# Optimization experiments

Measured on AMD Instinct MI355X. Metric: run time of the kernel, lower is better.

## Reference

```python
import jax, jax.numpy as jnp
from jax import lax

D_MODEL = 2048
BATCH = 1
SEQ = 16384
DEPTH = 1

HEAD_DIM = 128
ROPE_THETA = 10000.0
Q_BLOCK = 128
LN_EPS = 1e-5
DEEPNORM_ALPHA = (2 * DEPTH) ** 0.25
DEEPNORM_BETA = (8 * DEPTH) ** -0.25
FFN_HIDDEN = 256 * ((8 * D_MODEL // 3 + 255) // 256)

NSA_HEADS = 8
NSA_KV_GROUPS = 2
NSA_HPG = NSA_HEADS // NSA_KV_GROUPS
CMP_BLOCK = 32
CMP_STRIDE = 16
CMP_HIDDEN = 2 * HEAD_DIM
SEL_BLOCK = 64
SEL_TOPK = 16
WIN = 512

DIL_PATTERNS = ((128, 1), (512, 4), (2048, 16))
N_DIL = len(DIL_PATTERNS)
DIL_HPG = 4
DIL_HEADS = N_DIL * DIL_HPG

NSA_Q_W = NSA_HEADS * HEAD_DIM
NSA_KV_W = NSA_KV_GROUPS * HEAD_DIM
NSA_GATE_W = NSA_HEADS * 3
DIL_W = DIL_HEADS * HEAD_DIM
IN_SIZES = (NSA_Q_W, NSA_KV_W, NSA_KV_W, NSA_KV_W, NSA_KV_W, NSA_KV_W, NSA_KV_W, NSA_GATE_W,
            DIL_W, DIL_W, DIL_W, D_MODEL, D_MODEL)
IN_WIDTH = sum(IN_SIZES)
BRANCH_A_W = NSA_HEADS * HEAD_DIM
BRANCH_B_W = DIL_HPG * HEAD_DIM


def _layer_norm(x, g, b):
    xf = x.astype(jnp.float32)
    mu = jnp.mean(xf, -1, keepdims=True)
    var = jnp.mean(jnp.square(xf - mu), -1, keepdims=True)
    y = (xf - mu) * lax.rsqrt(var + LN_EPS) * g.astype(jnp.float32) + b.astype(jnp.float32)
    return y.astype(x.dtype)


def _swiglu(x, w_gate, w_up, w_down):
    return (jax.nn.silu(x @ w_gate) * (x @ w_up)) @ w_down


def _rope(x):
    s = x.shape[-2]
    inv = ROPE_THETA ** (-jnp.arange(0, HEAD_DIM, 2, dtype=jnp.float32) / HEAD_DIM)
    ang = jnp.arange(s, dtype=jnp.float32)[:, None] * inv[None, :]
    cos, sin = jnp.cos(ang), jnp.sin(ang)
    x1, x2 = jnp.split(x.astype(jnp.float32), 2, axis=-1)
    return jnp.concatenate([x1 * cos - x2 * sin, x2 * cos + x1 * sin], -1).astype(x.dtype)


def _masked_softmax(s, mask):
    s = jnp.where(mask, s, -jnp.inf)
    m = jnp.max(s, -1, keepdims=True)
    m = jnp.where(jnp.isfinite(m), m, 0.0)
    e = jnp.exp(s - m)
    d = jnp.sum(e, -1, keepdims=True)
    return e / jnp.where(d > 0, d, 1.0)


def _compress(t, pos, w1, w2):
    s = t.shape[2]
    n_cmp = (s - CMP_BLOCK) // CMP_STRIDE + 1
    idx = jnp.arange(n_cmp)[:, None] * CMP_STRIDE + jnp.arange(CMP_BLOCK)[None, :]
    blk = t[:, :, idx] + pos.astype(t.dtype)
    blk = blk.reshape(blk.shape[:3] + (CMP_BLOCK * HEAD_DIM,))
    return jax.nn.gelu(blk @ w1) @ w2


def _nsa(q, k_cmp, v_cmp, k_slc, v_slc, k_win, v_win, gate_logits,
         ck_pos, ck_w1, ck_w2, cv_pos, cv_w1, cv_w2):
    b, _, s, _ = q.shape
    G, HPG, dh = NSA_KV_GROUPS, NSA_HPG, HEAD_DIM
    scale = dh ** -0.5
    q_plain = q.reshape(b, G, HPG, s, dh)
    q_rot = _rope(q).reshape(b, G, HPG, s, dh)
    kc = _compress(k_cmp, ck_pos, ck_w1, ck_w2)
    vc = _compress(v_cmp, cv_pos, cv_w1, cv_w2)
    n_cmp = kc.shape[2]
    n_sel = s // SEL_BLOCK
    top = min(SEL_TOPK, n_sel)
    cmp_end = jnp.arange(n_cmp) * CMP_STRIDE + CMP_BLOCK - 1
    c0 = jnp.arange(n_cmp) * CMP_STRIDE
    s0 = jnp.arange(n_sel) * SEL_BLOCK
    overlap = jnp.clip(jnp.minimum(c0[:, None] + CMP_BLOCK, s0[None, :] + SEL_BLOCK)
                       - jnp.maximum(c0[:, None], s0[None, :]), 0)
    cmp_to_sel = overlap.astype(jnp.float32) / CMP_STRIDE
    ks = _rope(k_slc).reshape(b, G, n_sel, SEL_BLOCK, dh)
    vs = v_slc.reshape(b, G, n_sel, SEL_BLOCK, dh)
    pad = ((0, 0), (0, 0), (WIN, 0), (0, 0))
    kw = jnp.pad(_rope(k_win), pad)
    vw = jnp.pad(v_win, pad)
    gates = jax.nn.sigmoid(gate_logits.astype(jnp.float32)).reshape(b, s, G, HPG, 3).transpose(0, 2, 3, 1, 4)
    bi = jnp.arange(b)[:, None, None, None]
    gi = jnp.arange(G)[None, :, None, None]
    blk_id = jnp.arange(n_sel)

    def block(i):
        start = i * Q_BLOCK
        t = start + jnp.arange(Q_BLOCK)
        qc = lax.dynamic_slice_in_dim(q_plain, start, Q_BLOCK, axis=3)
        qr = lax.dynamic_slice_in_dim(q_rot, start, Q_BLOCK, axis=3)
        sc = jnp.einsum('bghqd,bgnd->bghqn', qc, kc).astype(jnp.float32) * scale
        pc = _masked_softmax(sc, cmp_end[None, :] <= t[:, None])
        o_cmp = jnp.einsum('bghqn,bgnd->bghqd', pc.astype(vc.dtype), vc)
        imp = jnp.einsum('bghqn,nj->bgqj', pc, cmp_to_sel)
        cur = t // SEL_BLOCK
        valid = blk_id[None, :] <= cur[:, None]
        forced = (blk_id[None, :] == 0) | (blk_id[None, :] == cur[:, None]) | (blk_id[None, :] == cur[:, None] - 1)
        imp = jnp.where(valid, jnp.where(forced, jnp.inf, imp), -jnp.inf)
        _, top_idx = lax.top_k(imp, top)
        k_sel = ks[bi, gi, top_idx].reshape(b, G, Q_BLOCK, top * SEL_BLOCK, dh)
        v_sel = vs[bi, gi, top_idx].reshape(b, G, Q_BLOCK, top * SEL_BLOCK, dh)
        kpos = (top_idx[..., None] * SEL_BLOCK + jnp.arange(SEL_BLOCK)).reshape(b, G, Q_BLOCK, top * SEL_BLOCK)
        sel_mask = kpos <= t[:, None]
        ssl = jnp.einsum('bghqd,bgqkd->bghqk', qr, k_sel).astype(jnp.float32) * scale
        ps = _masked_softmax(ssl, sel_mask[:, :, None])
        o_slc = jnp.einsum('bghqk,bgqkd->bghqd', ps.astype(v_sel.dtype), v_sel)
        kwb = lax.dynamic_slice_in_dim(kw, start, Q_BLOCK + WIN, axis=2)
        vwb = lax.dynamic_slice_in_dim(vw, start, Q_BLOCK + WIN, axis=2)
        wpos = start - WIN + jnp.arange(Q_BLOCK + WIN)
        wmask = (wpos[None, :] >= 0) & (wpos[None, :] <= t[:, None]) & (wpos[None, :] > t[:, None] - WIN)
        sw = jnp.einsum('bghqd,bgkd->bghqk', qr, kwb).astype(jnp.float32) * scale
        pw = _masked_softmax(sw, wmask)
        o_win = jnp.einsum('bghqk,bgkd->bghqd', pw.astype(vwb.dtype), vwb)
        g = lax.dynamic_slice_in_dim(gates, start, Q_BLOCK, axis=3)
        o = g[..., 0:1] * o_cmp + g[..., 1:2] * o_slc + g[..., 2:3] * o_win
        return o.astype(q.dtype)

    out = lax.map(block, jnp.arange(s // Q_BLOCK))
    return out.transpose(1, 0, 4, 2, 3, 5).reshape(b, s, NSA_HEADS * dh)


def _dilated(q, k, v):
    b, _, s, dh = q.shape
    scale = dh ** -0.5
    qg = q.reshape(b, N_DIL, DIL_HPG, s, dh)
    kg = k.reshape(b, N_DIL, DIL_HPG, s, dh)
    vg = v.reshape(b, N_DIL, DIL_HPG, s, dh)

    def block(i):
        start = i * Q_BLOCK
        t = start + jnp.arange(Q_BLOCK)
        qb = lax.dynamic_slice_in_dim(qg, start, Q_BLOCK, axis=3)
        outs, lses = [], []
        for gidx, (win, dil) in enumerate(DIL_PATTERNS):
            n_keys = win // dil + 1
            kpos = t[:, None] - dil * jnp.arange(n_keys)[None, :]
            idx = jnp.maximum(kpos, 0)
            kk = kg[:, gidx][:, :, idx]
            vv = vg[:, gidx][:, :, idx]
            sc = jnp.einsum('bhqd,bhqkd->bhqk', qb[:, gidx], kk).astype(jnp.float32) * scale
            sc = jnp.where(kpos >= 0, sc, -jnp.inf)
            lse = jax.nn.logsumexp(sc, axis=-1)
            p = jnp.exp(sc - lse[..., None])
            outs.append(jnp.einsum('bhqk,bhqkd->bhqd', p.astype(vv.dtype), vv).astype(jnp.float32))
            lses.append(lse)
        w = jax.nn.softmax(jnp.stack(lses), axis=0)
        o = jnp.sum(w[..., None] * jnp.stack(outs), axis=0)
        return o.astype(q.dtype)

    out = lax.map(block, jnp.arange(s // Q_BLOCK))
    return out.transpose(1, 0, 3, 2, 4).reshape(b, s, DIL_HPG * dh)


def _mixer(h, w_in, ck_pos, ck_w1, ck_w2, cv_pos, cv_w1, cv_w2, w_branch_a, w_branch_b, w_o):
    b, s, _ = h.shape
    proj = h @ w_in
    points, acc = [], 0
    for size in IN_SIZES[:-1]:
        acc += size
        points.append(acc)
    (q_a, kc, vc, ksl, vsl, kwn, vwn, g_nsa, q_b, k_b, v_b, g_a, g_b) = jnp.split(proj, points, axis=-1)

    def heads(t, n):
        return t.reshape(b, s, n, HEAD_DIM).transpose(0, 2, 1, 3)

    y_a = _nsa(heads(q_a, NSA_HEADS), heads(kc, NSA_KV_GROUPS), heads(vc, NSA_KV_GROUPS),
               heads(ksl, NSA_KV_GROUPS), heads(vsl, NSA_KV_GROUPS), heads(kwn, NSA_KV_GROUPS),
               heads(vwn, NSA_KV_GROUPS), g_nsa, ck_pos, ck_w1, ck_w2, cv_pos, cv_w1, cv_w2) @ w_branch_a
    y_b = _dilated(_rope(heads(q_b, DIL_HEADS)), _rope(heads(k_b, DIL_HEADS)), heads(v_b, DIL_HEADS)) @ w_branch_b
    merged = jax.nn.sigmoid(g_a) * y_a + jax.nn.sigmoid(g_b) * y_b
    return merged @ w_o


def setup_inputs(seed: int = 0) -> dict:
    key = jax.random.key(seed)
    ks = jax.random.split(key, 26)
    L = DEPTH

    def nrm(k, shape, scale):
        return jax.random.normal(k, shape, jnp.float32) * scale

    def gain(k):
        return 1.0 + nrm(k, (L, D_MODEL), 0.02)

    return {
        "x": nrm(ks[0], (BATCH, SEQ, D_MODEL), 1.0),
        "ffn1_w_gate": nrm(ks[1], (L, D_MODEL, FFN_HIDDEN), D_MODEL ** -0.5),
        "ffn1_w_up": nrm(ks[2], (L, D_MODEL, FFN_HIDDEN), D_MODEL ** -0.5),
        "ffn1_w_down": nrm(ks[3], (L, FFN_HIDDEN, D_MODEL), DEEPNORM_BETA * FFN_HIDDEN ** -0.5),
        "ln_ffn1_g": gain(ks[4]),
        "ln_ffn1_b": nrm(ks[5], (L, D_MODEL), 0.02),
        "w_in": nrm(ks[6], (L, D_MODEL, IN_WIDTH), D_MODEL ** -0.5),
        "cmp_k_pos": nrm(ks[7], (L, CMP_BLOCK, HEAD_DIM), 0.1),
        "cmp_k_w1": nrm(ks[8], (L, CMP_BLOCK * HEAD_DIM, CMP_HIDDEN), (CMP_BLOCK * HEAD_DIM) ** -0.5),
        "cmp_k_w2": nrm(ks[9], (L, CMP_HIDDEN, HEAD_DIM), CMP_HIDDEN ** -0.5),
        "cmp_v_pos": nrm(ks[10], (L, CMP_BLOCK, HEAD_DIM), 0.1),
        "cmp_v_w1": nrm(ks[11], (L, CMP_BLOCK * HEAD_DIM, CMP_HIDDEN), (CMP_BLOCK * HEAD_DIM) ** -0.5),
        "cmp_v_w2": nrm(ks[12], (L, CMP_HIDDEN, HEAD_DIM), CMP_HIDDEN ** -0.5),
        "w_branch_a": nrm(ks[13], (L, BRANCH_A_W, D_MODEL), BRANCH_A_W ** -0.5),
        "w_branch_b": nrm(ks[14], (L, BRANCH_B_W, D_MODEL), BRANCH_B_W ** -0.5),
        "w_o": nrm(ks[15], (L, D_MODEL, D_MODEL), DEEPNORM_BETA * D_MODEL ** -0.5),
        "ln_mix_g": gain(ks[16]),
        "ln_mix_b": nrm(ks[17], (L, D_MODEL), 0.02),
        "ffn2_w_gate": nrm(ks[18], (L, D_MODEL, FFN_HIDDEN), D_MODEL ** -0.5),
        "ffn2_w_up": nrm(ks[19], (L, D_MODEL, FFN_HIDDEN), D_MODEL ** -0.5),
        "ffn2_w_down": nrm(ks[20], (L, FFN_HIDDEN, D_MODEL), DEEPNORM_BETA * FFN_HIDDEN ** -0.5),
        "ln_ffn2_g": gain(ks[21]),
        "ln_ffn2_b": nrm(ks[22], (L, D_MODEL), 0.02),
    }
# ... rest of the reference not shown
```

## Files before the change

kernel.hip:

```cpp
#include <hip/hip_runtime.h>
#include <hip/hip_cooperative_groups.h>
#include <cstdio>
#include <cstdint>
#include <cmath>
namespace cg = cooperative_groups;

#define LAS __attribute__((address_space(3)))
typedef unsigned short bf16_t;
typedef short bf16x8 __attribute__((ext_vector_type(8)));
typedef short s16x4 __attribute__((ext_vector_type(4)));
typedef float f32x4 __attribute__((ext_vector_type(4)));
typedef float f32x2 __attribute__((ext_vector_type(2)));
typedef unsigned u32x4 __attribute__((ext_vector_type(4)));
typedef unsigned u32x2 __attribute__((ext_vector_type(2)));

constexpr int S = 16384, DM = 2048, FF = 5632, NGU = 2 * FF, NWIN = 11520, WIN_SRC = 11288, PLD = 7168, NOLD = 1536;
constexpr float ALPHA = 1.189207115002721f;
constexpr float LN_EPS = 1e-5f;
constexpr float SL2 = 0.08838834764831845f * 1.4426950408889634f;
constexpr int PC_QA = 0, PC_KC = 1024, PC_VC = 1280, PC_KSL = 1536, PC_VSL = 1792, PC_KWN = 2048, PC_VWN = 2304, PC_QB = 2560, PC_KB = 4096, PC_VB = 5632;
constexpr size_t MiB = 1u << 20;
constexpr size_t WS_WAB = 1 * MiB, WS_WO = 13 * MiB, WS_CW1K = 21 * MiB, WS_CW1V = 23 * MiB, WS_CW2K = 25 * MiB, WS_CW2V = 25 * MiB + 65536, WS_CBIAS = 25 * MiB + 131072;
constexpr size_t WS_KC = 26 * MiB, WS_VC = 26 * MiB + 524288, WS_GN = 27 * MiB;
constexpr size_t WS_HF = 32 * MiB, WS_HB = 160 * MiB, WS_BIG = 224 * MiB;
constexpr size_t WS_GU = WS_BIG, WS_DN = WS_BIG + 44 * MiB, WS_ACT = WS_BIG + 66 * MiB;
constexpr size_t WS_PROJ = WS_BIG, WS_ROPE = WS_BIG + 224 * MiB;
constexpr size_t WS_WIN = 466 * MiB, WS_NSAOUT = 466 * MiB, WS_END = 514 * MiB;

constexpr int VROW = 288, VBUF_BYTES = 32 * VROW;
constexpr int IMP_LD = 260;
constexpr int OUT_OFF = VBUF_BYTES + 4 * IMP_LD * 4 + 256 + 512;
constexpr int WAVE_LDS = OUT_OFF + 4096;
constexpr int LDS_BYTES = 147456;
static_assert(8 * WAVE_LDS + 16 <= LDS_BYTES && 131072 <= LDS_BYTES, "LDS map");

typedef __bf16 bf16x2_t __attribute__((ext_vector_type(2)));
__device__ __forceinline__ unsigned cvt_pk_bf16(float lo, float hi) { f32x2 v = {lo, hi}; bf16x2_t b = __builtin_convertvector(v, bf16x2_t); return __builtin_bit_cast(unsigned, b); }
__device__ __forceinline__ float bf2f(unsigned short b) { return __uint_as_float(((unsigned)b) << 16); }
__device__ __forceinline__ float bflo(unsigned w) { return __uint_as_float(w << 16); }
__device__ __forceinline__ float bfhi(unsigned w) { return __uint_as_float(w & 0xffff0000u); }
__device__ __forceinline__ float fsigmoid(float x) { return __builtin_amdgcn_rcpf(1.f + __expf(-x)); }
__device__ __forceinline__ float wave_sum(float v) {
#pragma unroll
    for (int o = 1; o < 64; o <<= 1) v += __shfl_xor(v, o);
    return v;
}
__device__ __forceinline__ u32x4 pack8(const f32x4 a, const f32x4 b) { u32x4 w; w.x = cvt_pk_bf16(a[0], a[1]); w.y = cvt_pk_bf16(a[2], a[3]); w.z = cvt_pk_bf16(b[0], b[1]); w.w = cvt_pk_bf16(b[2], b[3]); return w; }

namespace pg8 {
// ... 121 lines not shown
                *(u32x4*)(O + (size_t)(row0 + ai * 128 + m * 16) * FF + col0) = pack8(v[0], v[1]);
            }
    }
};
struct EpiResF32 {
    static constexpr bool PERM = false;
    const float* res; float* out; float a, b;
    __device__ __forceinline__ void operator()(const pg8::Acc& acc, const pg8::Unit& u, int wr, int wc, int fr, int fq) const {
        const int row0 = u.pm * 256 + wr * 64 + fr, col0 = u.pn * 256 + wc * 32 + 4 * fq;
#pragma unroll
        for (int ai = 0; ai < 2; ++ai)
#pragma unroll
            for (int m = 0; m < 4; ++m) {
                const size_t off = (size_t)(row0 + ai * 128 + m * 16) * DM + col0;
#pragma unroll
                for (int bj = 0; bj < 2; ++bj)
#pragma unroll
                    for (int n = 0; n < 2; ++n) { const f32x4 r = *(const f32x4*)(res + off + bj * 128 + n * 16); *(f32x4*)(out + off + bj * 128 + n * 16) = r * a + acc[ai][bj][m][n] * b; }
            }
    }
};
struct EpiWin {
    static constexpr bool PERM = true;
    bf16_t* proj; bf16_t* sigg; bf16_t* gn; const float* cs; const float* sn;
    __device__ __forceinline__ void operator()(const pg8::Acc& acc, const pg8::Unit& u, int wr, int wc, int fr, int fq) const {
        const int tile = u.pn, row0 = u.pm * 256 + wr * 64 + fr, cw = wc * 32 + 8 * fq;
        if (tile < 28) {
            const bool rope = (tile == 6) | (tile == 8) | (tile >= 10 && tile < 22);
            if (!rope) {
#pragma unroll
                for (int ai = 0; ai < 2; ++ai)
#pragma unroll
                    for (int m = 0; m < 4; ++m)
#pragma unroll
                        for (int bj = 0; bj < 2; ++bj)
                            *(u32x4*)(proj + (size_t)(row0 + ai * 128 + m * 16) * PLD + tile * 256 + bj * 128 + cw) = pack8(acc[ai][bj][m][0], acc[ai][bj][m][1]);
            } else {
                const int head = cw >> 6, d = cw & 63;
#pragma unroll
                for (int ai = 0; ai < 2; ++ai)
#pragma unroll
                    for (int m = 0; m < 4; ++m) {
                        const int row = row0 + ai * 128 + m * 16;
                        f32x4 o1[2], o2[2];
#pragma unroll
                        for (int n = 0; n < 2; ++n) {
                            const f32x4 c = *(const f32x4*)(cs + (size_t)row * 64 + d + 4 * n), s = *(const f32x4*)(sn + (size_t)row * 64 + d + 4 * n);
                            const f32x4 x1 = acc[ai][0][m][n], x2 = acc[ai][1][m][n];
                            o1[n] = x1 * c - x2 * s; o2[n] = x2 * c + x1 * s;
                        }
                        bf16_t* p = proj + (size_t)row * PLD + tile * 256 + head * 128 + d;
                        *(u32x4*)p = pack8(o1[0], o1[1]); *(u32x4*)(p + 64) = pack8(o2[0], o2[1]);
                    }
            }
        } else if (tile < 44) {
#pragma unroll
            for (int ai = 0; ai < 2; ++ai)
#pragma unroll
                for (int m = 0; m < 4; ++m)
#pragma unroll
                    for (int bj = 0; bj < 2; ++bj) {
                        f32x4 v[2];
#pragma unroll
                        for (int n = 0; n < 2; ++n)
#pragma unroll
                            for (int e = 0; e < 4; ++e) v[n][e] = fsigmoid(acc[ai][bj][m][n][e]);
                        *(u32x4*)(sigg + (size_t)(row0 + ai * 128 + m * 16) * 4096 + (tile - 28) * 256 + bj * 128 + cw) = pack8(v[0], v[1]);
                    }
        } else {
            if (wc == 0) {
#pragma unroll
                for (int ai = 0; ai < 2; ++ai)
#pragma unroll
                    for (int m = 0; m < 4; ++m) {
                        f32x4 v[2];
// ... 16 lines not shown
        for (int ai = 0; ai < 2; ++ai)
#pragma unroll
            for (int m = 0; m < 4; ++m)
#pragma unroll
                for (int bj = 0; bj < 2; ++bj) {
                    const int row = row0 + ai * 128 + m * 16, col = col0 + bj * 128;
                    const u32x4 gv = *(const u32x4*)(sg + (size_t)row * 4096 + col);
                    u32x4 pv = (u32x4){0u, 0u, 0u, 0u}; if (!FIRST) pv = *(const u32x4*)(O + (size_t)row * DM + col);
                    f32x4 v[2];
#pragma unroll
                    for (int n = 0; n < 2; ++n) {
                        const unsigned g0 = n ? gv.z : gv.x, g1 = n ? gv.w : gv.y, p0 = n ? pv.z : pv.x, p1 = n ? pv.w : pv.y;
                        const f32x4 y = acc[ai][bj][m][n];
                        v[n][0] = bflo(p0) + bflo(g0) * y[0]; v[n][1] = bfhi(p0) + bfhi(g0) * y[1];
                        v[n][2] = bflo(p1) + bflo(g1) * y[2]; v[n][3] = bfhi(p1) + bfhi(g1) * y[3];
                    }
                    *(u32x4*)(O + (size_t)row * DM + col) = pack8(v[0], v[1]);
                }
    }
};

__device__ __forceinline__ void tr_item(const float* W, int ldw, int k0, int scol0, int nvalid, bf16_t* WT, int ldt, int drow0, int dk0, LAS float* scr, int lane) {
    const int c = lane & 31;
#pragma unroll 8
    for (int i = 0; i < 32; ++i) { const int kk = 2 * i + (lane >> 5); scr[kk * 33 + c] = (c < nvalid) ? W[(size_t)(k0 + kk) * ldw + scol0 + c] : 0.f; }
    asm volatile("s_waitcnt lgkmcnt(0)" ::: "memory");
    const int c8 = lane & 7;
#pragma unroll
    for (int j = 0; j < 4; ++j) { const int n = (lane >> 3) + 8 * j; const LAS float* s = scr + (8 * c8) * 33 + n;
        u32x4 o; o.x = cvt_pk_bf16(s[0 * 33], s[1 * 33]); o.y = cvt_pk_bf16(s[2 * 33], s[3 * 33]); o.z = cvt_pk_bf16(s[4 * 33], s[5 * 33]); o.w = cvt_pk_bf16(s[6 * 33], s[7 * 33]);
        *(u32x4*)(WT + (size_t)(drow0 + n) * ldt + dk0 + 8 * c8) = o; }
    asm volatile("s_waitcnt lgkmcnt(0)" ::: "memory");
}
__device__ __forceinline__ int win_src_col(int r) {
    if (r >= WIN_SRC) return -1;
    if (r >= 11264) return 2560 + (r - 11264);
    const int tile = r >> 8; int j = r & 255;
    const bool rope = (tile == 6) | (tile == 8) | (tile >= 10 && tile < 22);
    if (rope) { const int q = j >> 6, d = j & 63; j = (q & 1) * 128 + (q >> 1) * 64 + d; }
    const int c = tile * 256 + j;
    return c < 2560 ? c : c + 24;
}
__device__ __forceinline__ void conv_ffn(const float* Wg, const float* Wu, const float* Wd, bf16_t* GU, bf16_t* DN, LAS float* scr, int gw, int ngw, int lane) {
    constexpr int I_G = 32 * 176;
    for (int it = gw; it < 2 * I_G; it += ngw) { const int which = it / I_G, r = it % I_G, kb = r / 176, nb = r % 176, c0 = nb * 32;
        tr_item(which ? Wu : Wg, FF, kb * 64, c0, 32, GU, DM, 256 * (c0 >> 7) + (c0 & 127) + which * 128, kb * 64, scr, lane); }
    for (int it = gw; it < 88 * 64; it += ngw) { const int kb = it / 64, nb = it % 64; tr_item(Wd, DM, kb * 64, nb * 32, 32, DN, FF, nb * 32, kb * 64, scr, lane); }
}
// ... 102 lines not shown
            u32x4 pw; pw.x = cvt_pk_bf16(p[0], p[1]); pw.y = cvt_pk_bf16(p[2], p[3]); pw.z = cvt_pk_bf16(p[4], p[5]); pw.w = cvt_pk_bf16(p[6], p[7]);
            const bf16x8 pf = __builtin_bit_cast(bf16x8, pw);
            const unsigned addr = (unsigned)(uintptr_t)(vbuf) + (4 * kq + (l16 >> 2)) * VROW + (l16 & 3) * 8;
#pragma unroll
            for (int hf = 0; hf < 2; ++hf) {
                s16x4 a[8];
                asm volatile("s_waitcnt lgkmcnt(0)\n\t"
                             "ds_read_b64_tr_b16 %0, %8 offset:0\n\t"    "ds_read_b64_tr_b16 %1, %8 offset:32\n\t"
                             "ds_read_b64_tr_b16 %2, %8 offset:64\n\t"   "ds_read_b64_tr_b16 %3, %8 offset:96\n\t"
                             "ds_read_b64_tr_b16 %4, %8 offset:4608\n\t" "ds_read_b64_tr_b16 %5, %8 offset:4640\n\t"
                             "ds_read_b64_tr_b16 %6, %8 offset:4672\n\t" "ds_read_b64_tr_b16 %7, %8 offset:4704\n\t"
                             "s_waitcnt lgkmcnt(0)"
                             : "=&v"(a[0]), "=&v"(a[1]), "=&v"(a[2]), "=&v"(a[3]), "=&v"(a[4]), "=&v"(a[5]), "=&v"(a[6]), "=&v"(a[7])
                             : "v"(addr + 128 * hf) : "memory");
#pragma unroll
                for (int d4 = 0; d4 < 4; ++d4) { const int db = 4 * hf + d4;
                    bf16x8 af; af[0] = a[d4][0]; af[1] = a[d4][1]; af[2] = a[d4][2]; af[3] = a[d4][3]; af[4] = a[d4 + 4][0]; af[5] = a[d4 + 4][1]; af[6] = a[d4 + 4][2]; af[7] = a[d4 + 4][3];
                    st.o[db] = __builtin_amdgcn_mfma_f32_16x16x32_bf16(af, pf, st.o[db], 0, 0, 0); }
            }
        }
        dcur = dnext;
    }
}
__device__ __forceinline__ float quad_total(float v) { v += __shfl_xor(v, 16); v += __shfl_xor(v, 32); return v; }

__device__ __forceinline__ void dilated_unit(int unit, const bf16_t* proj, bf16_t* nsaout, LAS unsigned char* vbuf, int lane) {
    const int l16 = lane & 15, kq = lane >> 4;
    const int hg = unit & 3, r16 = (unit >> 2) & 15, ut = unit >> 6;
    const int t0 = r16 + 256 * ut, tc = t0 + 16 * l16;
    AState st; astate_init(st);
#pragma unroll 1
    for (int pt = 0; pt < 3; ++pt) {
        const int d = pt == 0 ? 1 : (pt == 1 ? 4 : 16), head = 4 * pt + hg;
        const bf16_t* qrow = proj + (size_t)tc * PLD + PC_QB + head * 128 + 8 * kq;
        bf16x8 qf[4];
#pragma unroll
        for (int s = 0; s < 4; ++s) qf[s] = *(const bf16x8*)(qrow + 32 * s);
        const int nk = 129 + 240 / d, nsteps = (nk + 31) >> 5;
        const int lo = tc - 128 * d < 0 ? 0 : tc - 128 * d, hi = tc;
        const int base = t0 - 128 * d;
        const int i0 = base < 0 ? (-base + d - 1) / (32 * d) : 0;
        auto desc = [&](int i) { return base + 32 * d * (i0 + i); };
        attn_run<0, false>(qf, proj + PC_KB + head * 128, proj + PC_VB + head * 128, PLD, d, S - 1, desc, nsteps - i0, lo, hi, 0, st, vbuf, lane);
    }
    const float lt = quad_total(st.l), inv = lt > 0.f ? 1.f / lt : 0.f;
    bf16_t* op = nsaout + (size_t)tc * NOLD + 1024 + hg * 128 + 4 * kq;
// ... 21 lines not shown
    for (int ct = 0; ct < 16; ++ct) { const float bb = bias[16 * ct + l16];
#pragma unroll
        for (int r = 0; r < 4; ++r) { const float x = acc[ct][r] + bb; const float u2 = 1.5957691216f * (x + 0.044715f * x * x * x); const float gl = x * fsigmoid(u2);
            *(LAS bf16_t*)(scr + (4 * kq + r) * 528 + (16 * ct + l16) * 2) = (bf16_t)(cvt_pk_bf16(gl, 0.f) & 0xffffu); } }
    asm volatile("s_waitcnt lgkmcnt(0)" ::: "memory");
    f32x4 o2[8];
#pragma unroll
    for (int i = 0; i < 8; ++i) o2[i] = (f32x4){0.f, 0.f, 0.f, 0.f};
#pragma unroll
    for (int s = 0; s < 8; ++s) {
        const bf16x8 af = *(const LAS bf16x8*)(scr + l16 * 528 + (32 * s + 8 * kq) * 2);
#pragma unroll
        for (int dt = 0; dt < 8; ++dt) { const bf16x8 bfr = *(const bf16x8*)(w2t + (size_t)(16 * dt + l16) * 256 + 32 * s + 8 * kq);
            o2[dt] = __builtin_amdgcn_mfma_f32_16x16x32_bf16(af, bfr, o2[dt], 0, 0, 0); }
    }
    asm volatile("s_waitcnt lgkmcnt(0)" ::: "memory");
#pragma unroll
    for (int dt = 0; dt < 8; ++dt)
#pragma unroll
        for (int r = 0; r < 4; ++r) { const int nn = 16 * rt + 4 * kq + r; if (nn < 1023) outc[((size_t)g * 1024 + nn) * 128 + 16 * dt + l16] = (bf16_t)(cvt_pk_bf16(o2[dt][r], 0.f) & 0xffffu); }
}

__device__ __forceinline__ void nsa_unit(int unit, const bf16_t* proj, const bf16_t* kc, const bf16_t* vc, const bf16_t* gn, const float* cs, const float* sn,
                                         bf16_t* nsaout, LAS unsigned char* wl, int lane) {
    const int l16 = lane & 15, kq = lane >> 4;
    const int g = unit & 1, tb = unit >> 1, t0 = 4 * tb, qi = l16 >> 2, h = l16 & 3, tc = t0 + qi, head = 4 * g + h;
    LAS unsigned char* vbuf = wl; LAS float* imp = (LAS float*)(wl + VBUF_BYTES); LAS int* sel = (LAS int*)(wl + VBUF_BYTES + 4 * IMP_LD * 4);
    bf16x8 qf[4];
    { const bf16_t* qrow = proj + (size_t)tc * PLD + PC_QA + head * 128 + 8 * kq;
#pragma unroll
        for (int s = 0; s < 4; ++s) qf[s] = *(const bf16x8*)(qrow + 32 * s); }
    LAS u32x2* outl = (LAS u32x2*)(wl + OUT_OFF) + lane;
    for (int i = lane; i < 4 * IMP_LD; i += 64) imp[i] = 0.f;
    const int hic = (tc - 31) >> 4;
    const int nkmax = ((t0 + 3 - 31) >> 4) + 1, nsc = nkmax > 0 ? (nkmax + 31) >> 5 : 0;
    const bf16_t* kcg = kc + (size_t)g * 1024 * 128; const bf16_t* vcg = vc + (size_t)g * 1024 * 128;
    AState st; astate_init(st);
    { auto desc = [&](int i) { return 32 * i; };
      attn_run<1, false>(qf, kcg, vcg, 128, 1, 1022, desc, nsc, 0, hic, 0, st, vbuf, lane);
      { const float lt = quad_total(st.l); st.l = lt > 0.f ? 1.f / lt : 0.f; }
      asm volatile("s_waitcnt lgkmcnt(0)" ::: "memory");
      attn_run<2, false>(qf, kcg, vcg, 128, 1, 1022, desc, nsc, 0, hic, 0, st, vbuf, lane, imp); }
    const float g0 = bf2f(gn[(size_t)tc * 32 + head * 3 + 0]);
#pragma unroll
    for (int i = 0; i < 8; ++i) { const f32x4 o = st.o[i] * g0; u32x2 w; w.x = cvt_pk_bf16(o[0], o[1]); w.y = cvt_pk_bf16(o[2], o[3]); outl[64 * i] = w; }
    asm volatile("s_waitcnt lgkmcnt(0)" ::: "memory");
#pragma unroll
// ... 23 lines not shown
        for (int q = 0; q < 4; ++q) { unsigned a = key[q][0] > key[q][1] ? key[q][0] : key[q][1], b = key[q][2] > key[q][3] ? key[q][2] : key[q][3]; mx[q] = a > b ? a : b; }
#pragma unroll
        for (int o = 1; o < 64; o <<= 1)
#pragma unroll
            for (int q = 0; q < 4; ++q) { const unsigned other = (unsigned)__shfl_xor((int)mx[q], o); mx[q] = other > mx[q] ? other : mx[q]; }
#pragma unroll
        for (int q = 0; q < 4; ++q) {
#pragma unroll
            for (int i = 0; i < 4; ++i) if (key[q][i] == mx[q]) key[q][i] = 0u;
            if (lane == 0) sel[q * 16 + r] = mx[q] ? (int)(255u - (mx[q] & 255u)) : -1;
        }
    }
    asm volatile("s_waitcnt lgkmcnt(0)" ::: "memory");
    LAS int* list = (LAS int*)(wl + VBUF_BYTES + 4 * IMP_LD * 4 + 256);
    int nslc;
    { const int b = sel[lane], q = lane >> 4, cur0 = t0 >> 6;
      const bool forced = (b == 0) | (b == cur0) | (b == cur0 - 1);
      const bool valid = (b >= 0) & !(forced & (q > 0)); const unsigned long long mask = __ballot(valid);
      const int idx = __popcll(mask & ((1ull << lane) - 1ull)); nslc = 2 * __popcll(mask);
      if (valid) { const int qc = forced ? 4 : q; list[2 * idx] = (64 * b) | (qc << 20); list[2 * idx + 1] = (64 * b + 32) | (qc << 20); } }
    asm volatile("s_waitcnt lgkmcnt(0)" ::: "memory");
    astate_init(st);
    { auto desc = [&](int i) { return __builtin_amdgcn_readfirstlane(list[i]); };
      attn_run<0, true>(qf, proj + PC_KSL + 128 * g, proj + PC_VSL + 128 * g, PLD, 1, S - 1, desc, nslc, 0, tc, qi, st, vbuf, lane); }
    { const float g1 = bf2f(gn[(size_t)tc * 32 + head * 3 + 1]); const float lt = quad_total(st.l), inv = (lt > 0.f ? 1.f / lt : 0.f) * g1;
#pragma unroll
        for (int i = 0; i < 8; ++i) { const f32x4 o = st.o[i] * inv; u32x2 w = outl[64 * i]; w.x = cvt_pk_bf16(bflo(w.x) + o[0], bfhi(w.x) + o[1]); w.y = cvt_pk_bf16(bflo(w.y) + o[2], bfhi(w.y) + o[3]); outl[64 * i] = w; } }
    astate_init(st);
    { const int lo = tc - 511 < 0 ? 0 : tc - 511; const int i0 = t0 < 511 ? (511 - t0) >> 5 : 0;
      auto desc = [&](int i) { return t0 - 511 + 32 * (i0 + i); };
      attn_run<0, false>(qf, proj + PC_KWN + 128 * g, proj + PC_VWN + 128 * g, PLD, 1, S - 1, desc, 17 - i0, lo, tc, 0, st, vbuf, lane); }
    { const float g2 = bf2f(gn[(size_t)tc * 32 + head * 3 + 2]); const float lt = quad_total(st.l), inv = (lt > 0.f ? 1.f / lt : 0.f) * g2;
#pragma unroll
        for (int i = 0; i < 8; ++i) { const f32x4 o = st.o[i] * inv; u32x2 w = outl[64 * i]; w.x = cvt_pk_bf16(bflo(w.x) + o[0], bfhi(w.x) + o[1]); w.y = cvt_pk_bf16(bflo(w.y) + o[2], bfhi(w.y) + o[3]); outl[64 * i] = w; } }
    bf16_t* op = nsaout + (size_t)tc * NOLD + head * 128 + 4 * kq;
#pragma unroll
    for (int db = 0; db < 8; ++db) *(u32x2*)(op + 16 * db) = outl[64 * db];
}


#define XB_TMO      128
#define XB_XCNT(j)  (256  + 64 * (j))
#define XB_XSUB(j)  (1280 + 64 * (j))
#define XB_XGEN(j)  (2304 + 64 * (j))
#define XB_TOP      3328
#define XB_TOPGEN   3392
#define XCD_BAR_WORDS 3456
#define XB_SPIN_CAP (1u << 18)
__device__ __forceinline__ unsigned xb_ld(unsigned* p)              { return __hip_atomic_load(p, __ATOMIC_RELAXED, __HIP_MEMORY_SCOPE_AGENT); }
__device__ __forceinline__ unsigned xb_add(unsigned* p, unsigned v) { return __hip_atomic_fetch_add(p, v, __ATOMIC_RELAXED, __HIP_MEMORY_SCOPE_AGENT); }
__device__ __forceinline__ unsigned xb_xcc_id() { return (unsigned)__builtin_amdgcn_s_getreg((3 << 11) | 20) & 0xFu; }
#define XB_SPIN(cond, bar) do { unsigned _sp = 0; while (cond) { __builtin_amdgcn_s_sleep(1); \
    if ((++_sp & 255u) == 0u) { if (xb_ld(&(bar)[XB_TMO])) break; if (_sp > XB_SPIN_CAP) { atomicAdd(&(bar)[XB_TMO], 1u); break; } } } } while (0)
struct XcdBarrier { unsigned* bar; unsigned x; volatile LAS unsigned* st; };
// ... 50 lines not shown
    extern __shared__ __attribute__((aligned(16))) unsigned char lds_raw[];
    LAS unsigned char* lds = (LAS unsigned char*)lds_raw;
    cg::grid_group grid = cg::this_grid();
#define PHASE_WS unsigned long long wsv_ = (unsigned long long)P.ws; asm volatile("" : "+s"(wsv_)); unsigned char* ws = (unsigned char*)(__attribute__((address_space(1))) unsigned char*)wsv_; int tid = threadIdx.x; asm volatile("" : "+v"(tid)); \
    const int lane = tid & 63, wave = __builtin_amdgcn_readfirstlane(tid >> 6), G = gridDim.x, gw = blockIdx.x * 8 + wave, ngw = G * 8; \
    const size_t gtid = (size_t)blockIdx.x * 512 + tid, gthreads = (size_t)G * 512; \
    LAS unsigned char* wl = lds + wave * WAVE_LDS; LAS float* scr = (LAS float*)wl; (void)lane; (void)gw; (void)ngw; (void)gtid; (void)gthreads; (void)wl; (void)scr
#define WAB ((bf16_t*)(ws + WS_WAB))
#define WO ((bf16_t*)(ws + WS_WO))
#define CW1K ((bf16_t*)(ws + WS_CW1K))
#define CW1V ((bf16_t*)(ws + WS_CW1V))
#define CW2K ((bf16_t*)(ws + WS_CW2K))
#define CW2V ((bf16_t*)(ws + WS_CW2V))
#define CBIAS ((float*)(ws + WS_CBIAS))
#define KC ((bf16_t*)(ws + WS_KC))
#define VC ((bf16_t*)(ws + WS_VC))
#define GN ((bf16_t*)(ws + WS_GN))
#define HF ((float*)(ws + WS_HF))
#define HB ((bf16_t*)(ws + WS_HB))
#define GU ((bf16_t*)(ws + WS_GU))
#define DN ((bf16_t*)(ws + WS_DN))
#define ACT ((bf16_t*)(ws + WS_ACT))
#define PROJ ((bf16_t*)(ws + WS_PROJ))
#define RCOS ((float*)(ws + WS_ROPE))
#define RSIN ((float*)(ws + WS_ROPE) + (size_t)S * 64)
#define WINT ((bf16_t*)(ws + WS_WIN))
#define NSAOUT ((bf16_t*)(ws + WS_NSAOUT))
#define SIGG ((bf16_t*)P.out)
    pg8::StaticOrder SO;
#define CG_SYNC() do { asm volatile("s_waitcnt vmcnt(0) lgkmcnt(0)" ::: "memory"); grid.sync(); \
        if (__builtin_amdgcn_readfirstlane(threadIdx.x >> 6) == 0) { __builtin_amdgcn_fence(__ATOMIC_ACQUIRE, "agent"); asm volatile("s_waitcnt vmcnt(0)" ::: "memory"); } \
        __syncthreads(); } while (0)
    volatile LAS unsigned* xst = (volatile LAS unsigned*)(lds + 8 * WAVE_LDS);
    if (threadIdx.x < 2) xst[threadIdx.x] = 0u;
    __syncthreads();
    const XcdBarrier xbar = xcd_barrier_post((unsigned*)P.ws, xst);
#define GRID_SYNC() do { asm volatile("s_waitcnt vmcnt(0) lgkmcnt(0)" ::: "memory"); xcd_barrier(xbar); } while (0)

    { PHASE_WS;
        conv_ffn(P.in[1], P.in[2], P.in[3], GU, DN, scr, gw, ngw, lane);
        for (int it = gw; it < 32 * 360; it += ngw) { const int kb = it / 360, nb = it % 360, dr = nb * 32; const int sc = win_src_col(dr);
            tr_item(P.in[6], WIN_SRC, kb * 64, sc < 0 ? 0 : sc, sc < 0 ? 0 : (dr == 11264 ? 24 : 32), WINT, DM, dr, kb * 64, scr, lane); }
        for (int it = gw; it < 16 * 64; it += ngw) { const int kb = it / 64, nb = it % 64; tr_item(P.in[13], DM, kb * 64, nb * 32, 32, WAB, 1024, nb * 32, kb * 64, scr, lane); }
        for (int it = gw; it < 8 * 64; it += ngw) { const int kb = it / 64, nb = it % 64; tr_item(P.in[14], DM, kb * 64, nb * 32, 32, WAB + (size_t)DM * 1024, 512, nb * 32, kb * 64, scr, lane); }
        for (int it = gw; it < 32 * 64; it += ngw) { const int kb = it / 64, nb = it % 64; tr_item(P.in[15], DM, kb * 64, nb * 32, 32, WO, DM, nb * 32, kb * 64, scr, lane); }
        for (int it = gw; it < 2 * 64 * 8; it += ngw) { const int w = it / 512, r = it % 512, kb = r / 8, nb = r % 8; tr_item(w ? P.in[11] : P.in[8], 256, kb * 64, nb * 32, 32, w ? CW1V : CW1K, 4096, nb * 32, kb * 64, scr, lane); }
        for (int it = gw; it < 2 * 4 * 4; it += ngw) { const int w = it / 16, r = it % 16, kb = r / 4, nb = r % 4; tr_item(w ? P.in[12] : P.in[9], 128, kb * 64, nb * 32, 32, w ? CW2V : CW2K, 256, nb * 32, kb * 64, scr, lane); }
        { const float* x = P.in[0];
            for (size_t i = gtid; i < (size_t)S * DM / 8; i += gthreads) { const f32x4 a = *(const f32x4*)(x + 8 * i), b = *(const f32x4*)(x + 8 * i + 4); *(u32x4*)(HB + 8 * i) = pack8(a, b); } }
        for (int o = gw; o < 512; o += ngw) { const int w = o >> 8, c = o & 255; const float* pos = w ? P.in[10] : P.in[7]; const float* w1 = w ? P.in[11] : P.in[8];
            float s = 0.f; for (int kk = lane; kk < 4096; kk += 64) s += pos[kk] * w1[(size_t)kk * 256 + c];
            s = wave_sum(s); if (lane == 0) CBIAS[o] = s; }
    }
    CG_SYNC();
    { PHASE_WS; pg8::Gemm g{HB, GU, S, NGU, DM, DM, DM}; SO.init(S, NGU, G, (int)blockIdx.x); EpiSwiglu E{ACT}; pg8::gemm_phase(lds, g, SO, E); }
    GRID_SYNC();
    { PHASE_WS; pg8::Gemm g{ACT, DN, S, DM, FF, FF, FF}; SO.init(S, DM, G, (int)blockIdx.x); EpiResF32 E{P.in[0], HF, ALPHA, 0.5f}; pg8::gemm_phase(lds, g, SO, E); }
    GRID_SYNC();
    { PHASE_WS;
        ln_rows(HF, HF, HB, P.in[4], P.in[5], gw, ngw, lane);
        for (size_t i = gtid; i < (size_t)S * 64; i += gthreads) { const int t = (int)(i >> 6), j = (int)(i & 63); const float ang = (float)t * P.inv_freq[j]; RCOS[i] = cosf(ang); RSIN[i] = sinf(ang); }
    }
    GRID_SYNC();
    { PHASE_WS; pg8::Gemm g{HB, WINT, S, NWIN, DM, DM, DM}; SO.init(S, NWIN, G, (int)blockIdx.x); EpiWin E{PROJ, SIGG, GN, RCOS, RSIN}; pg8::gemm_phase(lds, g, SO, E); }
    GRID_SYNC();
    { PHASE_WS;
        if (wave == 0) { for (int u = blockIdx.x; u < 256; u += G) { const int kv = u >> 7; compress_unit(u, PROJ, kv ? CW1V : CW1K, kv ? CW2V : CW2K, CBIAS + 256 * kv, kv ? VC : KC, wl, lane); } }
        else { for (int u = blockIdx.x * 7 + (wave - 1); u < 4096; u += G * 7) dilated_unit(u, PROJ, NSAOUT, wl, lane); }
    }
    GRID_SYNC();
    { PHASE_WS;
      if ((G & 7) == 0) {
          const int bx = blockIdx.x, x = bx & 7, g = x & 1, wj = ((bx >> 3) * 4 + (x >> 1)) * 8 + wave, nwj = (G >> 1) * 8;
          for (int tb = wj; tb < 4096; tb += nwj) nsa_unit(2 * tb + g, PROJ, KC, VC, GN, RCOS, RSIN, NSAOUT, wl, lane);
      } else { for (int u = gw; u < 8192; u += ngw) nsa_unit(u, PROJ, KC, VC, GN, RCOS, RSIN, NSAOUT, wl, lane); } }
    GRID_SYNC();
    { PHASE_WS; SO.init(S, DM, G, (int)blockIdx.x);
      { pg8::Gemm g{NSAOUT, WAB, S, DM, 1024, NOLD, 1024}; EpiGate<true> E{SIGG, HB}; pg8::gemm_phase(lds, g, SO, E); }
      { pg8::Gemm g{NSAOUT + 1024, WAB + (size_t)DM * 1024, S, DM, 512, NOLD, 512}; EpiGate<false> E{SIGG + 2048, HB}; pg8::gemm_phase(lds, g, SO, E); } }
    GRID_SYNC();
    { PHASE_WS; pg8::Gemm g{HB, WO, S, DM, DM, DM, DM}; SO.init(S, DM, G, (int)blockIdx.x); EpiResF32 E{HF, HF, ALPHA, 1.0f}; pg8::gemm_phase(lds, g, SO, E); }
    GRID_SYNC();
    { PHASE_WS;
        ln_rows(HF, HF, HB, P.in[16], P.in[17], gw, ngw, lane);
        conv_ffn(P.in[18], P.in[19], P.in[20], GU, DN, scr, gw, ngw, lane);
    }
    GRID_SYNC();
    { PHASE_WS; pg8::Gemm g{HB, GU, S, NGU, DM, DM, DM}; SO.init(S, NGU, G, (int)blockIdx.x); EpiSwiglu E{ACT}; pg8::gemm_phase(lds, g, SO, E); }
    GRID_SYNC();
    { PHASE_WS; pg8::Gemm g{ACT, DN, S, DM, FF, FF, FF}; SO.init(S, DM, G, (int)blockIdx.x); EpiResF32 E{HF, P.out, ALPHA, 0.5f}; pg8::gemm_phase(lds, g, SO, E); }
    GRID_SYNC();
    { PHASE_WS; (void)ws; ln_rows(P.out, P.out, nullptr, P.in[21], P.in[22], gw, ngw, lane); }
}

extern "C" void kernel_launch(void* const* d_in, const int* in_sizes, int n_in, void* d_out, int out_size, void* d_ws, size_t ws_size, hipStream_t stream) {
    static int grid = 0;
    if (grid == 0) {
        if (n_in != 23 || out_size != S * DM || ws_size < WS_END) { fprintf(stderr, "kernel_launch: unexpected shapes (n_in %d out %d ws %zu, need %zu)\n", n_in, out_size, ws_size, (size_t)WS_END); grid = -1; return; }
// ... 17 lines not shown
```

Baseline: 4.829 ms.

## Store NSA selected/window K,V in MFMA fragment layout and read directly

The projection GEMM epilogue now writes the selected-branch and sliding-window K and V tiles straight into separate buffers laid out in MFMA-fragment order, and shrinks the main projection row stride. A new attention routine loads K and V fragments straight from global memory, replacing the LDS-staged path for those two NSA branches. The goal is to drop the LDS staging and shuffle cost in the attention inner loop. In exchange, V is written with scattered 2-byte stores in the epilogue. A separate tweak batches global loads into registers before the LDS writes in the weight transpose helper.

```diff
diff --git a/kernel.hip b/kernel.hip
--- a/kernel.hip
+++ b/kernel.hip
@@ -14,17 +14,17 @@
 typedef unsigned u32x4 __attribute__((ext_vector_type(4)));
 typedef unsigned u32x2 __attribute__((ext_vector_type(2)));
 
-constexpr int S = 16384, DM = 2048, FF = 5632, NGU = 2 * FF, NWIN = 11520, WIN_SRC = 11288, PLD = 7168, NOLD = 1536;
+constexpr int S = 16384, DM = 2048, FF = 5632, NGU = 2 * FF, NWIN = 11520, WIN_SRC = 11288, PLD = 6144, NOLD = 1536;
 constexpr float ALPHA = 1.189207115002721f;
 constexpr float LN_EPS = 1e-5f;
 constexpr float SL2 = 0.08838834764831845f * 1.4426950408889634f;
-constexpr int PC_QA = 0, PC_KC = 1024, PC_VC = 1280, PC_KSL = 1536, PC_VSL = 1792, PC_KWN = 2048, PC_VWN = 2304, PC_QB = 2560, PC_KB = 4096, PC_VB = 5632;
+constexpr int PC_QA = 0, PC_KC = 1024, PC_VC = 1280, PC_QB = 1536, PC_KB = 3072, PC_VB = 4608;
 constexpr size_t MiB = 1u << 20;
 constexpr size_t WS_WAB = 1 * MiB, WS_WO = 13 * MiB, WS_CW1K = 21 * MiB, WS_CW1V = 23 * MiB, WS_CW2K = 25 * MiB, WS_CW2V = 25 * MiB + 65536, WS_CBIAS = 25 * MiB + 131072;
 constexpr size_t WS_KC = 26 * MiB, WS_VC = 26 * MiB + 524288, WS_GN = 27 * MiB;
 constexpr size_t WS_HF = 32 * MiB, WS_HB = 160 * MiB, WS_BIG = 224 * MiB;
 constexpr size_t WS_GU = WS_BIG, WS_DN = WS_BIG + 44 * MiB, WS_ACT = WS_BIG + 66 * MiB;
-constexpr size_t WS_PROJ = WS_BIG, WS_ROPE = WS_BIG + 224 * MiB;
+constexpr size_t WS_PROJ = WS_BIG, WS_KSLF = WS_BIG + 192 * MiB, WS_VSLF = WS_BIG + 200 * MiB, WS_KWNF = WS_BIG + 208 * MiB, WS_VWNF = WS_BIG + 216 * MiB, WS_ROPE = WS_BIG + 224 * MiB;
 constexpr size_t WS_WIN = 466 * MiB, WS_NSAOUT = 466 * MiB, WS_END = 514 * MiB;
 
 constexpr int VROW = 288, VBUF_BYTES = 32 * VROW;
@@ -192,21 +192,42 @@
 };
 struct EpiWin {
     static constexpr bool PERM = true;
-    bf16_t* proj; bf16_t* sigg; bf16_t* gn; const float* cs; const float* sn;
+    bf16_t* proj; bf16_t* sigg; bf16_t* gn; const float* cs; const float* sn; bf16_t* kslf; bf16_t* vslf; bf16_t* kwnf; bf16_t* vwnf;
     __device__ __forceinline__ void operator()(const pg8::Acc& acc, const pg8::Unit& u, int wr, int wc, int fr, int fq) const {
         const int tile = u.pn, row0 = u.pm * 256 + wr * 64 + fr, cw = wc * 32 + 8 * fq;
         if (tile < 28) {
             const bool rope = (tile == 6) | (tile == 8) | (tile >= 10 && tile < 22);
+            const int dcol = (tile < 6 ? tile : tile - 4) * 256;
             if (!rope) {
-#pragma unroll
-                for (int ai = 0; ai < 2; ++ai)
-#pragma unroll
-                    for (int m = 0; m < 4; ++m)
-#pragma unroll
-                        for (int bj = 0; bj < 2; ++bj)
-                            *(u32x4*)(proj + (size_t)(row0 + ai * 128 + m * 16) * PLD + tile * 256 + bj * 128 + cw) = pack8(acc[ai][bj][m][0], acc[ai][bj][m][1]);
+                if (tile == 7 || tile == 9) {
+                    bf16_t* VF = tile == 7 ? vslf : vwnf;
+#pragma unroll
+                    for (int ai = 0; ai < 2; ++ai)
+#pragma unroll
+                        for (int m = 0; m < 4; ++m) {
+                            const int row = row0 + ai * 128 + m * 16, kp = row & 31;
+                            const size_t rbase = (size_t)(row >> 5) * 4096 + (size_t)(((kp >> 2) & 3) * 16) * 8 + 4 * (kp >> 4) + (kp & 3);
+#pragma unroll
+                            for (int bj = 0; bj < 2; ++bj) {
+                                const u32x4 w = pack8(acc[ai][bj][m][0], acc[ai][bj][m][1]);
+                                bf16_t* vb = VF + (size_t)bj * 512 * 4096 + rbase + (size_t)(cw >> 4) * 512 + (size_t)(cw & 15) * 8;
+                                vb[0] = (bf16_t)(w.x & 0xffffu); vb[8] = (bf16_t)(w.x >> 16); vb[16] = (bf16_t)(w.y & 0xffffu); vb[24] = (bf16_t)(w.y >> 16);
+                                vb[32] = (bf16_t)(w.z & 0xffffu); vb[40] = (bf16_t)(w.z >> 16); vb[48] = (bf16_t)(w.w & 0xffffu); vb[56] = (bf16_t)(w.w >> 16);
+                            }
+                        }
+                } else {
+#pragma unroll
+                    for (int ai = 0; ai < 2; ++ai)
+#pragma unroll
+                        for (int m = 0; m < 4; ++m)
+#pragma unroll
+                            for (int bj = 0; bj < 2; ++bj)
+                                *(u32x4*)(proj + (size_t)(row0 + ai * 128 + m * 16) * PLD + dcol + bj * 128 + cw) = pack8(acc[ai][bj][m][0], acc[ai][bj][m][1]);
+                }
             } else {
                 const int head = cw >> 6, d = cw & 63;
+                const bool frag = (tile == 6) | (tile == 8);
+                bf16_t* KF = tile == 6 ? kslf : kwnf;
 #pragma unroll
                 for (int ai = 0; ai < 2; ++ai)
 #pragma unroll
@@ -215,12 +236,17 @@
                         f32x4 o1[2], o2[2];
 #pragma unroll
                         for (int n = 0; n < 2; ++n) {
-                            const f32x4 c = *(const f32x4*)(cs + (size_t)row * 64 + d + 4 * n), s = *(const f32x4*)(sn + (size_t)row * 64 + d + 4 * n);
+                            const f32x4 c = *(const f32x4*)(cs + (size_t)row * 64 + d + 4 * n), sv = *(const f32x4*)(sn + (size_t)row * 64 + d + 4 * n);
                             const f32x4 x1 = acc[ai][0][m][n], x2 = acc[ai][1][m][n];
-                            o1[n] = x1 * c - x2 * s; o2[n] = x2 * c + x1 * s;
+                            o1[n] = x1 * c - x2 * sv; o2[n] = x2 * c + x1 * sv;
                         }
-                        bf16_t* p = proj + (size_t)row * PLD + tile * 256 + head * 128 + d;
-                        *(u32x4*)p = pack8(o1[0], o1[1]); *(u32x4*)(p + 64) = pack8(o2[0], o2[1]);
+                        if (frag) {
+                            bf16_t* kb = KF + ((size_t)head * 1024 + (row >> 4)) * 2048 + (size_t)(d >> 5) * 512 + (size_t)(((d >> 3) & 3) * 16 + (row & 15)) * 8;
+                            *(u32x4*)kb = pack8(o1[0], o1[1]); *(u32x4*)(kb + 1024) = pack8(o2[0], o2[1]);
+                        } else {
+                            bf16_t* p = proj + (size_t)row * PLD + dcol + head * 128 + d;
+                            *(u32x4*)p = pack8(o1[0], o1[1]); *(u32x4*)(p + 64) = pack8(o2[0], o2[1]);
+                        }
                     }
             }
         } else if (tile < 44) {
@@ -283,8 +309,11 @@
 
 __device__ __forceinline__ void tr_item(const float* W, int ldw, int k0, int scol0, int nvalid, bf16_t* WT, int ldt, int drow0, int dk0, LAS float* scr, int lane) {
     const int c = lane & 31;
-#pragma unroll 8
-    for (int i = 0; i < 32; ++i) { const int kk = 2 * i + (lane >> 5); scr[kk * 33 + c] = (c < nvalid) ? W[(size_t)(k0 + kk) * ldw + scol0 + c] : 0.f; }
+    float v[32];
+#pragma unroll
+    for (int i = 0; i < 32; ++i) { const int kk = 2 * i + (lane >> 5); v[i] = (c < nvalid) ? W[(size_t)(k0 + kk) * ldw + scol0 + c] : 0.f; }
+#pragma unroll
+    for (int i = 0; i < 32; ++i) { const int kk = 2 * i + (lane >> 5); scr[kk * 33 + c] = v[i]; }
     asm volatile("s_waitcnt lgkmcnt(0)" ::: "memory");
     const int c8 = lane & 7;
 #pragma unroll
@@ -433,6 +462,60 @@
         dcur = dnext;
     }
 }
+template <bool SLC, class Desc>
+__device__ __forceinline__ void attn_run_frag(const bf16x8 (&qf)[4], const bf16_t* __restrict__ KF, const bf16_t* __restrict__ VF, const Desc& desc, int n,
+                                              int lo_in, int hi, int qi, AState& st, int lane) {
+    if (n <= 0) return;
+    const int kq = lane >> 4;
+    bf16x8 kf[2][4];
+    int dcur = desc(0);
+    { const int pos0 = SLC ? (dcur & 0xfffff) : dcur; const bf16_t* kp = KF + ((size_t)(pos0 >> 4) * 256 + lane) * 8;
+#pragma unroll
+      for (int T = 0; T < 2; ++T)
+#pragma unroll
+          for (int s2 = 0; s2 < 4; ++s2) kf[T][s2] = *(const bf16x8*)(kp + (T * 4 + s2) * 512); }
+#pragma unroll 1
+    for (int i = 0; i < n; ++i) {
+        const int pos0 = SLC ? (dcur & 0xfffff) : dcur;
+        const int lo = SLC ? ((((dcur >> 20) == qi) | ((dcur >> 20) == 4)) ? 0 : (1 << 30)) : lo_in;
+        bf16x8 vf[8];
+        { const bf16_t* vp = VF + ((size_t)(pos0 >> 5) * 512 + lane) * 8;
+#pragma unroll
+          for (int db = 0; db < 8; ++db) vf[db] = *(const bf16x8*)(vp + db * 512); }
+        f32x4 sa[2] = {(f32x4){0.f, 0.f, 0.f, 0.f}, (f32x4){0.f, 0.f, 0.f, 0.f}};
+#pragma unroll
+        for (int T = 0; T < 2; ++T)
+#pragma unroll
+            for (int s2 = 0; s2 < 4; ++s2) sa[T] = __builtin_amdgcn_mfma_f32_16x16x32_bf16(kf[T][s2], qf[s2], sa[T], 0, 0, 0);
+        const int dnext = desc(i + 1 < n ? i + 1 : i);
+        { const int pn = SLC ? (dnext & 0xfffff) : dnext; const bf16_t* kp = KF + ((size_t)(pn >> 4) * 256 + lane) * 8;
+#pragma unroll
+          for (int T = 0; T < 2; ++T)
+#pragma unroll
+              for (int s2 = 0; s2 < 4; ++s2) kf[T][s2] = *(const bf16x8*)(kp + (T * 4 + s2) * 512); }
+        float sc[8]; bool vd[8]; float mx = -1e30f;
+#pragma unroll
+        for (int T = 0; T < 2; ++T)
+#pragma unroll
+            for (int r = 0; r < 4; ++r) { const int p = pos0 + 16 * T + 4 * kq + r; const bool v = (p >= lo) & (p <= hi); const float x = sa[T][r] * SL2;
+                sc[4 * T + r] = x; vd[4 * T + r] = v; mx = v ? fmaxf(mx, x) : mx; }
+        if (__builtin_amdgcn_ballot_w64(mx > st.m + 40.f) != 0ull) {
+            mx = fmaxf(mx, __shfl_xor(mx, 16)); mx = fmaxf(mx, __shfl_xor(mx, 32));
+            const float mn = fmaxf(st.m, mx), alpha = __builtin_amdgcn_exp2f(st.m - mn); st.m = mn; st.l *= alpha;
+#pragma unroll
+            for (int j = 0; j < 8; ++j) st.o[j] = st.o[j] * alpha;
+        }
+        float p[8], ps = 0.f;
+#pragma unroll
+        for (int j = 0; j < 8; ++j) { p[j] = vd[j] ? __builtin_amdgcn_exp2f(sc[j] - st.m) : 0.f; ps += p[j]; }
+        st.l += ps;
+        u32x4 pw; pw.x = cvt_pk_bf16(p[0], p[1]); pw.y = cvt_pk_bf16(p[2], p[3]); pw.z = cvt_pk_bf16(p[4], p[5]); pw.w = cvt_pk_bf16(p[6], p[7]);
+        const bf16x8 pf = __builtin_bit_cast(bf16x8, pw);
+#pragma unroll
+        for (int db = 0; db < 8; ++db) st.o[db] = __builtin_amdgcn_mfma_f32_16x16x32_bf16(vf[db], pf, st.o[db], 0, 0, 0);
+        dcur = dnext;
+    }
+}
 __device__ __forceinline__ float quad_total(float v) { v += __shfl_xor(v, 16); v += __shfl_xor(v, 32); return v; }
 
 __device__ __forceinline__ void dilated_unit(int unit, const bf16_t* proj, bf16_t* nsaout, LAS unsigned char* vbuf, int lane) {
@@ -500,7 +583,7 @@
 }
 
 __device__ __forceinline__ void nsa_unit(int unit, const bf16_t* proj, const bf16_t* kc, const bf16_t* vc, const bf16_t* gn, const float* cs, const float* sn,
-                                         bf16_t* nsaout, LAS unsigned char* wl, int lane) {
+                                         const bf16_t* kslf, const bf16_t* vslf, const bf16_t* kwnf, const bf16_t* vwnf, bf16_t* nsaout, LAS unsigned char* wl, int lane) {
     const int l16 = lane & 15, kq = lane >> 4;
     const int g = unit & 1, tb = unit >> 1, t0 = 4 * tb, qi = l16 >> 2, h = l16 & 3, tc = t0 + qi, head = 4 * g + h;
     LAS unsigned char* vbuf = wl; LAS float* imp = (LAS float*)(wl + VBUF_BYTES); LAS int* sel = (LAS int*)(wl + VBUF_BYTES + 4 * IMP_LD * 4);
@@ -570,14 +653,16 @@
     asm volatile("s_waitcnt lgkmcnt(0)" ::: "memory");
     astate_init(st);
     { auto desc = [&](int i) { return __builtin_amdgcn_readfirstlane(list[i]); };
-      attn_run<0, true>(qf, proj + PC_KSL + 128 * g, proj + PC_VSL + 128 * g, PLD, 1, S - 1, desc, nslc, 0, tc, qi, st, vbuf, lane); }
+      unsigned long long goff = (unsigned long long)g * S * 128; asm volatile("" : "+s"(goff));
+      attn_run_frag<true>(qf, kslf + goff, vslf + goff, desc, nslc, 0, tc, qi, st, lane); }
     { const float g1 = bf2f(gn[(size_t)tc * 32 + head * 3 + 1]); const float lt = quad_total(st.l), inv = (lt > 0.f ? 1.f / lt : 0.f) * g1;
 #pragma unroll
         for (int i = 0; i < 8; ++i) { const f32x4 o = st.o[i] * inv; u32x2 w = outl[64 * i]; w.x = cvt_pk_bf16(bflo(w.x) + o[0], bfhi(w.x) + o[1]); w.y = cvt_pk_bf16(bflo(w.y) + o[2], bfhi(w.y) + o[3]); outl[64 * i] = w; } }
     astate_init(st);
-    { const int lo = tc - 511 < 0 ? 0 : tc - 511; const int i0 = t0 < 511 ? (511 - t0) >> 5 : 0;
-      auto desc = [&](int i) { return t0 - 511 + 32 * (i0 + i); };
-      attn_run<0, false>(qf, proj + PC_KWN + 128 * g, proj + PC_VWN + 128 * g, PLD, 1, S - 1, desc, 17 - i0, lo, tc, 0, st, vbuf, lane); }
+    { const int lo = tc - 511 < 0 ? 0 : tc - 511; const int first = t0 < 511 ? 0 : (t0 - 511) >> 5, last = (t0 + 3) >> 5;
+      auto desc = [&](int i) { return 32 * (first + i); };
+      unsigned long long goff = (unsigned long long)g * S * 128; asm volatile("" : "+s"(goff));
+      attn_run_frag<false>(qf, kwnf + goff, vwnf + goff, desc, last - first + 1, lo, tc, 0, st, lane); }
     { const float g2 = bf2f(gn[(size_t)tc * 32 + head * 3 + 2]); const float lt = quad_total(st.l), inv = (lt > 0.f ? 1.f / lt : 0.f) * g2;
 #pragma unroll
         for (int i = 0; i < 8; ++i) { const f32x4 o = st.o[i] * inv; u32x2 w = outl[64 * i]; w.x = cvt_pk_bf16(bflo(w.x) + o[0], bfhi(w.x) + o[1]); w.y = cvt_pk_bf16(bflo(w.y) + o[2], bfhi(w.y) + o[3]); outl[64 * i] = w; } }
@@ -674,6 +759,10 @@
 #define DN ((bf16_t*)(ws + WS_DN))
 #define ACT ((bf16_t*)(ws + WS_ACT))
 #define PROJ ((bf16_t*)(ws + WS_PROJ))
+#define KSLF ((bf16_t*)(ws + WS_KSLF))
+#define VSLF ((bf16_t*)(ws + WS_VSLF))
+#define KWNF ((bf16_t*)(ws + WS_KWNF))
+#define VWNF ((bf16_t*)(ws + WS_VWNF))
 #define RCOS ((float*)(ws + WS_ROPE))
 #define RSIN ((float*)(ws + WS_ROPE) + (size_t)S * 64)
 #define WINT ((bf16_t*)(ws + WS_WIN))
@@ -714,7 +803,7 @@
         for (size_t i = gtid; i < (size_t)S * 64; i += gthreads) { const int t = (int)(i >> 6), j = (int)(i & 63); const float ang = (float)t * P.inv_freq[j]; RCOS[i] = cosf(ang); RSIN[i] = sinf(ang); }
     }
     GRID_SYNC();
-    { PHASE_WS; pg8::Gemm g{HB, WINT, S, NWIN, DM, DM, DM}; SO.init(S, NWIN, G, (int)blockIdx.x); EpiWin E{PROJ, SIGG, GN, RCOS, RSIN}; pg8::gemm_phase(lds, g, SO, E); }
+    { PHASE_WS; pg8::Gemm g{HB, WINT, S, NWIN, DM, DM, DM}; SO.init(S, NWIN, G, (int)blockIdx.x); EpiWin E{PROJ, SIGG, GN, RCOS, RSIN, KSLF, VSLF, KWNF, VWNF}; pg8::gemm_phase(lds, g, SO, E); }
     GRID_SYNC();
     { PHASE_WS;
         if (wave == 0) { for (int u = blockIdx.x; u < 256; u += G) { const int kv = u >> 7; compress_unit(u, PROJ, kv ? CW1V : CW1K, kv ? CW2V : CW2K, CBIAS + 256 * kv, kv ? VC : KC, wl, lane); } }
@@ -724,8 +813,8 @@
     { PHASE_WS;
       if ((G & 7) == 0) {
           const int bx = blockIdx.x, x = bx & 7, g = x & 1, wj = ((bx >> 3) * 4 + (x >> 1)) * 8 + wave, nwj = (G >> 1) * 8;
-          for (int tb = wj; tb < 4096; tb += nwj) nsa_unit(2 * tb + g, PROJ, KC, VC, GN, RCOS, RSIN, NSAOUT, wl, lane);
-      } else { for (int u = gw; u < 8192; u += ngw) nsa_unit(u, PROJ, KC, VC, GN, RCOS, RSIN, NSAOUT, wl, lane); } }
+          for (int tb = wj; tb < 4096; tb += nwj) nsa_unit(2 * tb + g, PROJ, KC, VC, GN, RCOS, RSIN, KSLF, VSLF, KWNF, VWNF, NSAOUT, wl, lane);
+      } else { for (int u = gw; u < 8192; u += ngw) nsa_unit(u, PROJ, KC, VC, GN, RCOS, RSIN, KSLF, VSLF, KWNF, VWNF, NSAOUT, wl, lane); } }
     GRID_SYNC();
     { PHASE_WS; SO.init(S, DM, G, (int)blockIdx.x);
       { pg8::Gemm g{NSAOUT, WAB, S, DM, 1024, NOLD, 1024}; EpiGate<true> E{SIGG, HB}; pg8::gemm_phase(lds, g, SO, E); }
```

After: 4.419 ms. 8.5% less time.
